# Kernel optimization log

Measured on AMD Instinct MI355X. Metric: run time of the kernel, lower is better.

## Reference

```python
"""Two layers of a parallel-branch hybrid backbone for a diffusion / flow-matching generator over latent tokens.

Each layer is ONE pre-norm adaLN-modulated mixer sub-layer. A single combined input projection of the
modulated RMSNorm output feeds three parallel branches (each with its own SiLU gate path):
  A) FNet-style Fourier mixing: Re(2-D DFT over (positions, group channels)) for 4 channel groups, then a per-group linear map
  B) PoolFormer-style multi-scale pooling: centred windows 2/4/8/16 (cumulative-sum form) minus the token, per-group linear, per-channel scale
  C) bidirectional RetNet retention (chunkwise-recurrent form), 8 heads, multi-scale per-head decay, separate decays per direction
Each branch is projected to D_MODEL, branches are merged by per-channel sigmoid gates (from the same combined projection), then one output projection.
Context tokens are an un-noised prefix passing through the same weights (modulated by c_ctx); they only read context, latent tokens read
context only through the retention scan state carried over from the context scans (Fourier / pooling treat the two as separate sequences).

Inputs:  x (BATCH, SEQ, D_MODEL), c (BATCH, D_MODEL), ctx (BATCH, CTX_LEN, D_MODEL), c_ctx (D_MODEL,), per-layer weights stacked over DEPTH.
Output:  (BATCH, SEQ, D_MODEL) latent stream after the final RMSNorm.
"""
import math
import jax, jax.numpy as jnp
from jax import lax

D_MODEL = 2048
BATCH = 4
SEQ = 4096
DEPTH = 2

CTX_LEN = 256
GRID_W = 64
MIX_WIDTH = D_MODEL
F_GROUPS = 4
F_WIDTH = MIX_WIDTH // 4
F_GDIM = F_WIDTH // F_GROUPS
POOL_WINDOWS = (2, 4, 8, 16)
P_GROUPS = len(POOL_WINDOWS)
P_WIDTH = MIX_WIDTH // 4
P_GDIM = P_WIDTH // P_GROUPS
RET_WIDTH = MIX_WIDTH // 2
RET_HEADS = 8
RET_DK = RET_WIDTH // RET_HEADS
RET_CHUNK = 128
N_BRANCH = 3
ROPE_BASE = 10000.0
EPS = 1e-6

F_X_OFF = 0
F_G_OFF = F_X_OFF + F_WIDTH
P_X_OFF = F_G_OFF + F_WIDTH
P_G_OFF = P_X_OFF + P_WIDTH
R_Q_OFF = P_G_OFF + P_WIDTH
R_K_OFF = R_Q_OFF + RET_WIDTH
R_V_OFF = R_K_OFF + RET_WIDTH
R_G_OFF = R_V_OFF + RET_WIDTH
MG_OFF = R_G_OFF + RET_WIDTH
IN_WIDTH = MG_OFF + N_BRANCH * D_MODEL


def rms_norm(x, g):
    xf = x.astype(jnp.float32)
    y = xf * lax.rsqrt(jnp.mean(xf * xf, axis=-1, keepdims=True) + EPS)
    return (y * g.astype(jnp.float32)).astype(x.dtype)


def head_rms(o):
    return o * lax.rsqrt(jnp.mean(o * o, axis=-1, keepdims=True) + EPS)


def to_heads(u):
    B, N, _ = u.shape
    return u.reshape(B, N, RET_HEADS, RET_DK).transpose(0, 2, 1, 3).astype(jnp.float32)


def rope_axis(x, pos):
    nf = x.shape[-1] // 2
    inv = ROPE_BASE ** (-jnp.arange(nf, dtype=jnp.float32) / nf)
    ang = pos.astype(jnp.float32)[:, None] * inv[None, :]
    cos, sin = jnp.cos(ang), jnp.sin(ang)
    x1, x2 = x[..., :nf], x[..., nf:]
    return jnp.concatenate([x1 * cos - x2 * sin, x1 * sin + x2 * cos], axis=-1)


def rope_2d(x, rows, cols):
    h = x.shape[-1] // 2
    return jnp.concatenate([rope_axis(x[..., :h], rows), rope_axis(x[..., h:], cols)], axis=-1)


def fourier_mix(u, w_fourier):
    B, N, _ = u.shape
    ug = u.astype(jnp.float32).reshape(B, N, F_GROUPS, F_GDIM)
    mixed = jnp.fft.fft2(ug, axes=(1, 3), norm="ortho").real
    y = jnp.einsum("bngc,gcd->bngd", mixed, w_fourier.astype(jnp.float32))
    return y.reshape(B, N, F_WIDTH).astype(u.dtype)


def pool_mix(u, w_pool, pool_scale):
    B, N, _ = u.shape
    uf = u.astype(jnp.float32).reshape(B, N, P_GROUPS, P_GDIM)
    cs = jnp.concatenate([jnp.zeros((B, 1, P_GROUPS, P_GDIM), jnp.float32), jnp.cumsum(uf, axis=1)], axis=1)
    t = jnp.arange(N)
    outs = []
    for g, w in enumerate(POOL_WINDOWS):
        lo = jnp.clip(t - w // 2, 0, N)
        hi = jnp.clip(t + w // 2, 0, N)
        cs_g = cs[:, :, g]
        cnt = (hi - lo).astype(jnp.float32)[None, :, None]
        outs.append((cs_g[:, hi] - cs_g[:, lo]) / cnt - uf[:, :, g])
    pooled = jnp.stack(outs, axis=2)
    y = jnp.einsum("bngc,gcd->bngd", pooled, w_pool.astype(jnp.float32)).reshape(B, N, P_WIDTH)
    return (y * pool_scale.astype(jnp.float32)).astype(u.dtype)


def retention_scan(q, k, v, log_gamma, s0):
    B, H, N, d = q.shape
    C = RET_CHUNK
    nc = N // C
    qc = q.reshape(B, H, nc, C, d)
    kc = k.reshape(B, H, nc, C, d)
    vc = v.reshape(B, H, nc, C, d)
    i = jnp.arange(C, dtype=jnp.float32)
    lg = log_gamma[:, None]
    diff = i[:, None] - i[None, :]
    mask = jnp.where(diff >= 0, jnp.exp(lg[:, :, None] * jnp.maximum(diff, 0.0)), 0.0)
    scores = jnp.einsum("bhnid,bhnjd->bhnij", qc, kc) * mask[None, :, None]
    o_intra = jnp.einsum("bhnij,bhnje->bhnie", scores, vc)
    k_dec = kc * jnp.exp(lg * (C - 1 - i))[None, :, None, :, None]
    kv = jnp.einsum("bhnjd,bhnje->nbhde", k_dec, vc)
    chunk_decay = jnp.exp(log_gamma * C)[None, :, None, None]

    def step(s, kv_n):
        return chunk_decay * s + kv_n, s

    s_final, s_prev = lax.scan(step, s0, kv)
    q_dec = qc * jnp.exp(lg * (i + 1))[None, :, None, :, None]
    o_cross = jnp.einsum("bhnid,nbhde->bhnie", q_dec, s_prev)
    return (o_intra + o_cross).reshape(B, H, N, d), s_final


def retention_final_state(k, v, log_gamma):
    N = k.shape[2]
    w = jnp.exp(log_gamma[:, None] * (N - 1 - jnp.arange(N, dtype=jnp.float32))[None, :])
    return jnp.einsum("bhnd,hn,bhne->bhde", k, w, v)


def hybrid_mixer(h, w_in, w_fourier, w_pool, pool_scale, log_gamma,
                 w_up_fourier, w_up_pool, w_up_ret, w_out, pos, s0_fwd, s0_bwd):
    B, N, _ = h.shape
    proj = h @ w_in
    f_x, f_g = proj[..., F_X_OFF:F_G_OFF], proj[..., F_G_OFF:P_X_OFF]
    p_x, p_g = proj[..., P_X_OFF:P_G_OFF], proj[..., P_G_OFF:R_Q_OFF]
    q = to_heads(proj[..., R_Q_OFF:R_K_OFF]) * (RET_DK ** -0.5)
    k = to_heads(proj[..., R_K_OFF:R_V_OFF])
    v = to_heads(proj[..., R_V_OFF:R_G_OFF])
    r_g = proj[..., R_G_OFF:MG_OFF]
    gate_logits = proj[..., MG_OFF:].reshape(B, N, N_BRANCH, D_MODEL)
    if pos is not None:
        q = rope_2d(q, pos[0], pos[1])
        k = rope_2d(k, pos[0], pos[1])
    y_f = (fourier_mix(f_x, w_fourier) * jax.nn.silu(f_g)) @ w_up_fourier
    y_p = (pool_mix(p_x, w_pool, pool_scale) * jax.nn.silu(p_g)) @ w_up_pool
    o_f, s_f = retention_scan(q, k, v, log_gamma[0], s0_fwd)
    o_b, s_b = retention_scan(jnp.flip(q, 2), jnp.flip(k, 2), jnp.flip(v, 2), log_gamma[1], s0_bwd)
    o = head_rms(o_f + jnp.flip(o_b, 2)).transpose(0, 2, 1, 3).reshape(B, N, RET_WIDTH).astype(h.dtype)
    y_r = (o * jax.nn.silu(r_g)) @ w_up_ret
    g = jax.nn.sigmoid(gate_logits.astype(jnp.float32)).astype(h.dtype)
    merged = g[:, :, 0] * y_f + g[:, :, 1] * y_p + g[:, :, 2] * y_r
    return (merged @ w_out).astype(h.dtype), s_f, s_b


def setup_inputs(seed: int = 0) -> dict:
    key = jax.random.key(seed)
    ks = jax.random.split(key, 20)
    f32 = jnp.float32
    D = D_MODEL

    def nrm(k, shape, scale):
        return jax.random.normal(k, shape, f32) * scale

    base_decay = (5.0 + jnp.arange(RET_HEADS, dtype=f32)) * math.log(2.0)
    return {
        "x": nrm(ks[0], (BATCH, SEQ, D), 1.0),
        "c": nrm(ks[1], (BATCH, D), 1.0),
        "ctx": nrm(ks[2], (BATCH, CTX_LEN, D), 1.0),
        "c_ctx": nrm(ks[3], (D,), 1.0),
        "w_ada": nrm(ks[4], (DEPTH, D, 3 * D), D ** -0.5),
        "b_ada": nrm(ks[5], (DEPTH, 3 * D), 0.01),
        "norm_g": 1.0 + nrm(ks[6], (DEPTH, D), 0.02),
        "w_in": nrm(ks[7], (DEPTH, D, IN_WIDTH), D ** -0.5),
        "w_fourier": nrm(ks[8], (DEPTH, F_GROUPS, F_GDIM, F_GDIM), F_GDIM ** -0.5),
        "w_pool": nrm(ks[9], (DEPTH, P_GROUPS, P_GDIM, P_GDIM), P_GDIM ** -0.5),
        "pool_scale": 1.0 + nrm(ks[10], (DEPTH, P_WIDTH), 0.02),
        "ret_decay_logit": base_decay[None, None, :] + nrm(ks[11], (DEPTH, 2, RET_HEADS), 0.1),
        "w_up_fourier": nrm(ks[12], (DEPTH, F_WIDTH, D), F_WIDTH ** -0.5),
        "w_up_pool": nrm(ks[13], (DEPTH, P_WIDTH, D), P_WIDTH ** -0.5),
        "w_up_ret": nrm(ks[14], (DEPTH, RET_WIDTH, D), RET_WIDTH ** -0.5),
        "w_out": nrm(ks[15], (DEPTH, D, D), D ** -0.5),
        "final_norm_g": 1.0 + nrm(ks[16], (D,), 0.02),
    }


def reference(x, c, ctx, c_ctx, w_ada, b_ada, norm_g, w_in, w_fourier, w_pool, pool_scale,
              ret_decay_logit, w_up_fourier, w_up_pool, w_up_ret, w_out, final_norm_g):
    B, N, _ = x.shape
    ROWS = N // GRID_W
    grid_r, grid_c = jnp.meshgrid(jnp.arange(ROWS), jnp.arange(GRID_W), indexing="ij")
    pos = (grid_r.reshape(-1), grid_c.reshape(-1))
    silu_c = jax.nn.silu(c)
    silu_cc = jax.nn.silu(c_ctx)
    s_zero = jnp.zeros((ctx.shape[0], RET_HEADS, RET_DK, RET_DK), jnp.float32)
    for l in range(DEPTH):
        last = l == DEPTH - 1
        mod = silu_c @ w_ada[l] + b_ada[l]
        shift, scale, gate = jnp.split(mod[:, None, :], 3, axis=-1)
        mod_c = silu_cc @ w_ada[l] + b_ada[l]
        shift_c, scale_c, gate_c = jnp.split(mod_c, 3, axis=-1)
        log_gamma = jax.nn.log_sigmoid(ret_decay_logit[l].astype(jnp.float32))
        h = rms_norm(x, norm_g[l]) * (1.0 + scale) + shift
        hc = rms_norm(ctx, norm_g[l]) * (1.0 + scale_c) + shift_c
        if last:
            kv_c = hc @ w_in[l][:, R_K_OFF:R_G_OFF]
            k_c = to_heads(kv_c[..., :RET_WIDTH])
            v_c = to_heads(kv_c[..., RET_WIDTH:])
            s_f = retention_final_state(k_c, v_c, log_gamma[0])
            s_b = retention_final_state(jnp.flip(k_c, 2), jnp.flip(v_c, 2), log_gamma[1])
        else:
            y_c, s_f, s_b = hybrid_mixer(hc, w_in[l], w_fourier[l], w_pool[l], pool_scale[l], log_gamma,
                                         w_up_fourier[l], w_up_pool[l], w_up_ret[l], w_out[l],
                                         None, s_zero, s_zero)
        y, _, _ = hybrid_mixer(h, w_in[l], w_fourier[l], w_pool[l], pool_scale[l], log_gamma,
                               w_up_fourier[l], w_up_pool[l], w_up_ret[l], w_out[l],
                               pos, s_f, s_b)
        x = x + gate * y
        if not last:
            ctx = ctx + gate_c * y_c
    return rms_norm(x, final_norm_g)
```

## Files before the change

kernel.hip:

```cpp
#include <hip/hip_runtime.h>
#include <hip/hip_cooperative_groups.h>
#include <cstdio>
#include <cstdint>
namespace cg = cooperative_groups;

#define LAS __attribute__((address_space(3)))
typedef unsigned short bf16_t;
typedef short bf16x8 __attribute__((ext_vector_type(8)));
typedef float f32x4 __attribute__((ext_vector_type(4)));
typedef float f32x2 __attribute__((ext_vector_type(2)));
typedef unsigned u32x4 __attribute__((ext_vector_type(4)));
typedef unsigned u32x2 __attribute__((ext_vector_type(2)));

constexpr int D = 2048, NB = 4, SEQ = 4096, CTXL = 256, DEPTH = 2;
constexpr int MLAT = NB * SEQ, MCTX = NB * CTXL, MTOT = MLAT + MCTX;
constexpr int INW = 12288;
constexpr int LDX = 2048 + 64;
constexpr int OFF_FX = 0, OFF_FG = 512, OFF_PX = 1024, OFF_PG = 1536, OFF_Q = 2048, OFF_K = 3072, OFF_V = 4096, OFF_RG = 5120, OFF_MG = 6144;
constexpr int NH = 8, DK = 128, CH = 128;
constexpr int NCH_L = SEQ / CH, NCH_C = CTXL / CH, NCH = NCH_L + NCH_C;
constexpr float EPS = 1e-6f;
constexpr float TWO_PI = 6.283185307179586f;

constexpr size_t MiB = 1u << 20;
constexpr size_t WS_MOD = 0;
constexpr size_t WS_LG = 248 * 1024;
constexpr size_t WS_WCST = 256 * 1024;
constexpr size_t WS_WPT = 512 * 1024;
constexpr size_t WS_A1 = 640 * 1024;
constexpr size_t WS_A3 = 656 * 1024;
constexpr size_t WS_BAR = 704 * 1024;
constexpr size_t WS_WIN = 1 * MiB;
constexpr size_t WS_WUP = 51 * MiB;
constexpr size_t WS_WOUT = 60 * MiB;
constexpr size_t WS_XN = 69 * MiB;
constexpr size_t WS_PROJ = 140 * MiB;
constexpr size_t WS_XFIN = WS_PROJ;
constexpr size_t WS_CTX1 = 548 * MiB;
constexpr size_t WS_KVT = 556 * MiB;
constexpr size_t WS_MERGED = WS_KVT;
constexpr size_t WS_SST = 627 * MiB;
constexpr size_t WS_TP = 695 * MiB;
constexpr size_t WS_END = 730 * MiB;
static_assert(WS_WIN + (size_t)12288 * LDX * 2 <= WS_WUP && WS_WUP + (size_t)2048 * LDX * 2 <= WS_WOUT && WS_WOUT + (size_t)2048 * LDX * 2 <= WS_XN && WS_XN + (size_t)MTOT * LDX * 2 <= WS_PROJ
              && WS_PROJ + (size_t)MTOT * INW * 2 <= WS_CTX1 && WS_MERGED + (size_t)MTOT * LDX * 2 <= WS_SST && WS_KVT + (size_t)32 * 34 * 2 * 16384 * 2 <= WS_SST && WS_SST + (size_t)32 * 34 * 2 * 16384 * 2 <= WS_TP
              && WS_TP + ((size_t)4 * 64 * 512 * 128 + (size_t)4 * 4 * 512 * 128) * 2 <= WS_END, "d_ws map");
constexpr size_t TP_CTX_OFF = (size_t)4 * 64 * 512 * 128;

constexpr int LDS_BYTES = 147456;
constexpr int WGM_IN = 4, WGM_UP = 4, WGM_OUT = 4;

__device__ __forceinline__ unsigned f2bf(float f) { unsigned u = __float_as_uint(f); return (u + 0x7fffu + ((u >> 16) & 1u)) >> 16; }
__device__ __forceinline__ unsigned pk2(float lo, float hi) { return f2bf(lo) | (f2bf(hi) << 16); }
__device__ __forceinline__ float bflo(unsigned w) { return __uint_as_float(w << 16); }
__device__ __forceinline__ float bfhi(unsigned w) { return __uint_as_float(w & 0xffff0000u); }
__device__ __forceinline__ float bf2f(bf16_t b) { return __uint_as_float(((unsigned)b) << 16); }
__device__ __forceinline__ unsigned cvt_pk_bf16(float lo, float hi) { unsigned r; asm volatile("v_cvt_pk_bf16_f32 %0, %1, %2" : "=v"(r) : "v"(lo), "v"(hi)); return r; }
__device__ __forceinline__ float sigmoidf_(float x) { return __builtin_amdgcn_rcpf(1.0f + __expf(-x)); }
__device__ __forceinline__ f32x4 mfma16(bf16x8 a, bf16x8 b, f32x4 c) { return __builtin_amdgcn_mfma_f32_16x16x32_bf16(a, b, c, 0, 0, 0); }
__device__ __forceinline__ bf16x8 as_bf16x8(u32x4 v) { return __builtin_bit_cast(bf16x8, v); }
__device__ __forceinline__ float sin_rev(float r) { return __builtin_amdgcn_sinf(r); }
__device__ __forceinline__ float cos_rev(float r) { return __builtin_amdgcn_cosf(r); }
#define LDS_WAIT() asm volatile("s_waitcnt lgkmcnt(0)" ::: "memory")
__device__ __forceinline__ void unpack8(const u32x4 v, float (&f)[8]) {
    f[0] = bflo(v.x); f[1] = bfhi(v.x); f[2] = bflo(v.y); f[3] = bfhi(v.y); f[4] = bflo(v.z); f[5] = bfhi(v.z); f[6] = bflo(v.w); f[7] = bfhi(v.w);
}
__device__ __forceinline__ u32x4 pack8(const float (&f)[8]) { u32x4 w; w.x = pk2(f[0], f[1]); w.y = pk2(f[2], f[3]); w.z = pk2(f[4], f[5]); w.w = pk2(f[6], f[7]); return w; }

namespace pg8 {
constexpr int BM = 256, BK = 64, HALF = 128, HTB = HALF * BK * 2, STAGE_BYTES = 8 * HTB, NXCD = 8;
__device__ __forceinline__ int lds_byte(int r, int c) { const int st = (r >> 4) * 2 + (c >> 5), rr = r & 15, cc = c & 31, ob = rr * 64 + cc * 2; return st * 1024 + (ob ^ (((ob >> 9) & 1) << 5)); }
__device__ __forceinline__ void stage_rc(int b, int& R, int& C) { const int st = b / 1024, sb = b % 1024, swz = sb ^ (((sb >> 9) & 1) << 5); R = (st >> 1) * 16 + swz / 64; C = (st & 1) * 32 + (swz % 64) / 2; }
__device__ __forceinline__ int perm32(int rho) { const int n = rho >> 4, i = rho & 15; return 8 * (i >> 2) + 4 * n + (i & 3); }

struct Unit { int pm, pn; };
struct Gemm { const bf16_t* A; const bf16_t* Bt; int lda, ldb, M, N, K; };

struct StaticOrder {
    int nM, nN, nwg, G, c, WGM, xpm, xpn, xn;
    __device__ void init(int M, int N, int G_, int c_, int wgm) { nM = M / BM; nN = N / BM; nwg = nM * nN; G = G_; c = c_; WGM = wgm; xn = 0; xpm = 0; xpn = 0; }
    __device__ void add_extra(int pm0, int pn0, int n) { xpm = pm0; xpn = pn0; xn = n; }
    __device__ bool next(int i, Unit& u) const {
        const long L = (long)i * G + c;
        if (L >= nwg) { const int e = (int)(L - nwg); if (e >= xn) return false; u.pm = xpm + (e & 3); u.pn = xpn + (e >> 2); return true; }
        int wgid = (int)L; { const int q = nwg / NXCD, r = nwg % NXCD, xcd = wgid % NXCD, off = wgid / NXCD; wgid = (xcd < r ? xcd * (q + 1) : r * (q + 1) + (xcd - r) * q) + off; }
        const int nig = WGM * nN, gid = wgid / nig, fm = gid * WGM, gsz = (nM - fm) < WGM ? (nM - fm) : WGM;
        u.pm = fm + ((wgid % nig) % gsz); u.pn = (wgid % nig) / gsz; return true;
    }
};

template <class Epi>
__device__ __forceinline__ void gemm_phase(LAS unsigned char* lds, const Gemm g, const StaticOrder& S, const Epi& E) {
    int tid = threadIdx.x; asm volatile("" : "+v"(tid));
    const int wid = __builtin_amdgcn_readfirstlane(tid >> 6), lane = tid & 63, wr = wid >> 2, wc = wid & 3, fr = lane & 15, fq = lane >> 4;
    const int K = g.K, nt = K / BK;
    unsigned voffA[2], voffB[2];
#pragma unroll
    for (int i = 0; i < 2; ++i) { int R, C; stage_rc(tid * 16 + i * 8192, R, C); const int Rb = Epi::PERM ? ((R & ~31) + perm32(R & 31)) : R;
        voffA[i] = (unsigned)(R * g.lda + C) * 2u; voffB[i] = (unsigned)(Rb * g.ldb + C) * 2u; }
    const size_t kstep = (size_t)(BK * 2);
    const size_t hstepA = (size_t)HALF * g.lda * 2, hstepB = (size_t)HALF * g.ldb * 2;
    const size_t tstepA = 2 * hstepA, tstepB = 2 * hstepB;
    const unsigned ldsw = (unsigned)wid * 1024u;
    const int aoff = lds_byte(wr * 64 + fr, fq * 8), boff = lds_byte(wc * 32 + fr, fq * 8);
#define PG8_SA(b, h) (((b) * 2 + (h)) * HTB)
#define PG8_SB(b, h) ((4 + (b) * 2 + (h)) * HTB)
#define PG8_STAGE(bufoff, gbase, voff) do { _Pragma("unroll") for (int _i = 0; _i < 2; ++_i) \
        __builtin_amdgcn_global_load_lds((const unsigned*)((const char*)(gbase) + (voff)[_i]), (LAS unsigned*)(lds + (bufoff) + ldsw + _i * 8192), 16, 0, 0); } while (0)
#define PG8_LDA(dst, b, h) do { _Pragma("unroll") for (int m = 0; m < 4; ++m) _Pragma("unroll") for (int k = 0; k < 2; ++k) dst[m][k] = *(const LAS bf16x8*)(lds + PG8_SA(b, h) + aoff + m * 2048 + k * 1024); } while (0)
#define PG8_LDB(dst, b, h) do { _Pragma("unroll") for (int n = 0; n < 2; ++n) _Pragma("unroll") for (int k = 0; k < 2; ++k) dst[n][k] = *(const LAS bf16x8*)(lds + PG8_SB(b, h) + boff + n * 2048 + k * 1024); } while (0)
#define PG8_MMA(ai, bj, At, Bt) do { __builtin_amdgcn_s_setprio(1); _Pragma("unroll") for (int m = 0; m < 4; ++m) _Pragma("unroll") for (int n = 0; n < 2; ++n) _Pragma("unroll") for (int k = 0; k < 2; ++k) \
        acc[ai][bj][m][n] = __builtin_amdgcn_mfma_f32_16x16x32_bf16(Bt[n][k], At[m][k], acc[ai][bj][m][n], 0, 0, 0); __builtin_amdgcn_s_setprio(0); } while (0)
#define PG8_WAIT_V(n) asm volatile("s_waitcnt vmcnt(" #n ")" ::: "memory")
#define PG8_WAIT_L(n) asm volatile("s_waitcnt lgkmcnt(" #n ")" ::: "memory")
#define PG8_BAR __builtin_amdgcn_s_barrier()
#define PG8_SCHED __builtin_amdgcn_sched_barrier(0)
    Unit cur, nxt; int ui = 0;
    if (!S.next(0, cur)) return;
    f32x4 acc[2][2][4][2];
#pragma unroll
    for (int a = 0; a < 2; ++a)
#pragma unroll
        for (int b = 0; b < 2; ++b)
#pragma unroll
            for (int m = 0; m < 4; ++m)
#pragma unroll
                for (int n = 0; n < 2; ++n) acc[a][b][m][n] = (f32x4){0.f, 0.f, 0.f, 0.f};
    bf16x8 At[4][2], B0[2][2], B1[2][2];
    const char* cA = (const char*)g.A + (size_t)cur.pm * tstepA; const char* cB = (const char*)g.Bt + (size_t)cur.pn * tstepB;
    PG8_STAGE(PG8_SB(0, 0), cB, voffB); PG8_STAGE(PG8_SB(0, 1), cB + hstepB, voffB); PG8_STAGE(PG8_SA(0, 0), cA, voffA); PG8_STAGE(PG8_SA(0, 1), cA + hstepA, voffA);
    if (wr == 1) PG8_BAR;
    PG8_WAIT_V(2); PG8_BAR;
    PG8_STAGE(PG8_SB(1, 0), cB + kstep, voffB); PG8_STAGE(PG8_SA(1, 0), cA + kstep, voffA); PG8_STAGE(PG8_SB(1, 1), cB + hstepB + kstep, voffB);
    PG8_WAIT_V(6); PG8_BAR;
    for (;;) {
        const bool has_next = S.next(ui + 1, nxt);
        const char* nA = has_next ? (const char*)g.A + (size_t)nxt.pm * tstepA : cA; const char* nB = has_next ? (const char*)g.Bt + (size_t)nxt.pn * tstepB : cB;
#pragma unroll 1
        for (int seg = 0; seg < (Epi::MIDK ? 3 : 1); ++seg) {
        const int t0 = Epi::MIDK ? seg * 8 : 0, t1 = Epi::MIDK ? (seg == 2 ? nt : seg * 8 + 8) : nt;
        if constexpr (Epi::MIDK) { if (seg > 0) { PG8_SCHED;
            asm volatile("s_cmp_lg_u32 %0, 0\n\ts_cbranch_scc1 1f\n\ts_barrier\n1:" :: "s"(wr) : "memory", "scc");
            E.mid(acc, cur, t0, wr, wc, fr, fq);
            asm volatile("s_cmp_lg_u32 %0, 1\n\ts_cbranch_scc1 1f\n\ts_barrier\n1:" :: "s"(wr) : "memory", "scc");
            PG8_SCHED; } }
#pragma unroll 1
        for (int t = t0; t < t1; t += 2) {
            const bool last = (t == nt - 2);
            const char* a1 = cA + (size_t)(t + 1) * kstep;
            const char* a2 = last ? nA : cA + (size_t)(t + 2) * kstep; const char* b2 = last ? nB : cB + (size_t)(t + 2) * kstep;
            const char* a3 = a2 + kstep; const char* b3 = b2 + kstep;
            PG8_LDB(B0, 0, 0); PG8_LDB(B1, 0, 1); PG8_SCHED; PG8_LDA(At, 0, 0); PG8_STAGE(PG8_SA(1, 1), a1 + hstepA, voffA);
            PG8_WAIT_V(8); PG8_WAIT_L(0); PG8_BAR; PG8_MMA(0, 0, At, B0); PG8_MMA(0, 1, At, B1); PG8_BAR; PG8_SCHED;
            PG8_LDA(At, 0, 1); PG8_STAGE(PG8_SB(0, 0), b2, voffB); PG8_STAGE(PG8_SB(0, 1), b2 + hstepB, voffB); PG8_STAGE(PG8_SA(0, 0), a2, voffA);
            PG8_WAIT_V(8); PG8_WAIT_L(0); PG8_BAR; PG8_MMA(1, 0, At, B0); PG8_MMA(1, 1, At, B1); PG8_BAR; PG8_SCHED;
            PG8_LDB(B0, 1, 0); PG8_LDB(B1, 1, 1); PG8_SCHED; PG8_LDA(At, 1, 0); PG8_STAGE(PG8_SA(0, 1), a2 + hstepA, voffA);
            PG8_WAIT_V(8); PG8_WAIT_L(0); PG8_BAR; PG8_MMA(0, 0, At, B0); PG8_MMA(0, 1, At, B1); PG8_BAR; PG8_SCHED;
            PG8_LDA(At, 1, 1); PG8_STAGE(PG8_SB(1, 0), b3, voffB); PG8_STAGE(PG8_SB(1, 1), b3 + hstepB, voffB); PG8_STAGE(PG8_SA(1, 0), a3, voffA);
            PG8_WAIT_V(8); PG8_WAIT_L(0); PG8_BAR; PG8_MMA(1, 0, At, B0); PG8_MMA(1, 1, At, B1); PG8_BAR; PG8_SCHED;
        }
        }
        if constexpr (Epi::ALIGN) { if (wr == 0) PG8_BAR; }
        E(acc, cur, wr, wc, fr, fq);
        if (!has_next) break;
#pragma unroll
        for (int a = 0; a < 2; ++a)
#pragma unroll
            for (int b = 0; b < 2; ++b)
#pragma unroll
                for (int m = 0; m < 4; ++m)
#pragma unroll
                    for (int n = 0; n < 2; ++n) acc[a][b][m][n] = (f32x4){0.f, 0.f, 0.f, 0.f};
        cur = nxt; cA = nA; cB = nB; ++ui;
        if constexpr (Epi::ALIGN) { if (wr == 1) PG8_BAR; }
    }
    PG8_WAIT_V(0);
    if constexpr (!Epi::ALIGN) { if (wr == 0) PG8_BAR; }
    PG8_BAR;
#undef PG8_SA
#undef PG8_SB
#undef PG8_STAGE
#undef PG8_LDA
#undef PG8_LDB
#undef PG8_MMA
#undef PG8_WAIT_V
#undef PG8_WAIT_L
#undef PG8_BAR
#undef PG8_SCHED
}

struct EpiInProj {
    static constexpr bool PERM = true, MIDK = false, ALIGN = false;
    bf16_t* O;
    __device__ __forceinline__ void mid(f32x4 (&)[2][2][4][2], const Unit&, int, int, int, int, int) const {}
    __device__ __forceinline__ void operator()(const f32x4 (&acc)[2][2][4][2], const Unit& u, int wr, int wc, int fr, int fq) const {
        const int pn = u.pn;
        int act = 0;
        if (pn >= 24) act = 2; else if ((pn >= 2 && pn < 4) || (pn >= 6 && pn < 8) || (pn >= 20)) act = 1; else if (pn >= 8 && pn < 12) act = 3;
        int row0 = u.pm * BM + wr * 64 + fr, col0 = pn * BM + wc * 32 + 8 * fq; asm volatile("" : "+v"(row0), "+v"(col0));
#pragma unroll
        for (int ai = 0; ai < 2; ++ai)
#pragma unroll
            for (int m = 0; m < 4; ++m) { bf16_t* rowp = O + (size_t)(row0 + ai * HALF + m * 16) * INW + col0;
#pragma unroll
                for (int bj = 0; bj < 2; ++bj) { f32x4 v0 = acc[ai][bj][m][0], v1 = acc[ai][bj][m][1];
                    if (act == 1) {
#pragma unroll
                        for (int j = 0; j < 4; ++j) { v0[j] = v0[j] * sigmoidf_(v0[j]); v1[j] = v1[j] * sigmoidf_(v1[j]); } }
                    else if (act == 2) {
#pragma unroll
                        for (int j = 0; j < 4; ++j) { v0[j] = sigmoidf_(v0[j]); v1[j] = sigmoidf_(v1[j]); } }
                    else if (act == 3) { v0 = v0 * 0.08838834764831845f; v1 = v1 * 0.08838834764831845f; }
                    u32x4 w; w.x = cvt_pk_bf16(v0[0], v0[1]); w.y = cvt_pk_bf16(v0[2], v0[3]); w.z = cvt_pk_bf16(v1[0], v1[1]); w.w = cvt_pk_bf16(v1[2], v1[3]);
                    *(u32x4*)(rowp + bj * HALF) = w; } }
    }
};

struct EpiUp {
    static constexpr bool PERM = true, MIDK = true, ALIGN = true;
    const bf16_t* P;
    bf16_t* O;
    __device__ __forceinline__ void mid(f32x4 (&acc)[2][2][4][2], const Unit& u, int t, int wr, int wc, int fr, int fq) const {
        const int br = (t == 8) ? 0 : 1;
        int row0 = u.pm * BM + wr * 64 + fr, col0 = u.pn * BM + wc * 32 + 8 * fq; asm volatile("" : "+v"(row0), "+v"(col0));
#pragma unroll
        for (int ai = 0; ai < 2; ++ai) {
            u32x4 ga[4][2], gb[4][2];
#pragma unroll
            for (int m = 0; m < 4; ++m) { const bf16_t* gp = P + (size_t)(row0 + ai * HALF + m * 16) * INW + OFF_MG + br * 2048 + col0;
#pragma unroll
                for (int bj = 0; bj < 2; ++bj) { ga[m][bj] = *(const u32x4*)(gp + bj * HALF); gb[m][bj] = *(const u32x4*)(gp + 2048 + bj * HALF); } }
#pragma unroll
            for (int m = 0; m < 4; ++m)
#pragma unroll
                for (int bj = 0; bj < 2; ++bj) { const u32x4 a_ = ga[m][bj], b_ = gb[m][bj];
                    f32x4 r0, r1;
                    r0[0] = bflo(a_.x) * __builtin_amdgcn_rcpf(bflo(b_.x)); r0[1] = bfhi(a_.x) * __builtin_amdgcn_rcpf(bfhi(b_.x));
                    r0[2] = bflo(a_.y) * __builtin_amdgcn_rcpf(bflo(b_.y)); r0[3] = bfhi(a_.y) * __builtin_amdgcn_rcpf(bfhi(b_.y));
                    r1[0] = bflo(a_.z) * __builtin_amdgcn_rcpf(bflo(b_.z)); r1[1] = bfhi(a_.z) * __builtin_amdgcn_rcpf(bfhi(b_.z));
                    r1[2] = bflo(a_.w) * __builtin_amdgcn_rcpf(bflo(b_.w)); r1[3] = bfhi(a_.w) * __builtin_amdgcn_rcpf(bfhi(b_.w));
                    acc[ai][bj][m][0] = acc[ai][bj][m][0] * r0; acc[ai][bj][m][1] = acc[ai][bj][m][1] * r1; }
            asm volatile("" ::: "memory"); }
    }
    __device__ __forceinline__ void operator()(const f32x4 (&acc)[2][2][4][2], const Unit& u, int wr, int wc, int fr, int fq) const {
        int row0 = u.pm * BM + wr * 64 + fr, col0 = u.pn * BM + wc * 32 + 8 * fq; asm volatile("" : "+v"(row0), "+v"(col0));
#pragma unroll
        for (int ai = 0; ai < 2; ++ai) {
            u32x4 gc[4][2];
#pragma unroll
            for (int m = 0; m < 4; ++m) { const bf16_t* gp = P + (size_t)(row0 + ai * HALF + m * 16) * INW + OFF_MG + 2 * 2048 + col0;
#pragma unroll
                for (int bj = 0; bj < 2; ++bj) gc[m][bj] = *(const u32x4*)(gp + bj * HALF); }
#pragma unroll
            for (int m = 0; m < 4; ++m) { bf16_t* rowp = O + (size_t)(row0 + ai * HALF + m * 16) * LDX + col0;
#pragma unroll
                for (int bj = 0; bj < 2; ++bj) { const u32x4 g_ = gc[m][bj];
                    const f32x4 v0 = acc[ai][bj][m][0], v1 = acc[ai][bj][m][1];
                    u32x4 w; w.x = cvt_pk_bf16(v0[0] * bflo(g_.x), v0[1] * bfhi(g_.x)); w.y = cvt_pk_bf16(v0[2] * bflo(g_.y), v0[3] * bfhi(g_.y));
                    w.z = cvt_pk_bf16(v1[0] * bflo(g_.z), v1[1] * bfhi(g_.z)); w.w = cvt_pk_bf16(v1[2] * bflo(g_.w), v1[3] * bfhi(g_.w));
                    *(u32x4*)(rowp + bj * HALF) = w; } }
            asm volatile("" ::: "memory"); }
    }
};

struct EpiOut {
    static constexpr bool PERM = true, MIDK = false, ALIGN = true;
    const float* xold_f32; const bf16_t* xold_b16; bf16_t* xnew_b16; const float* xold_ctx; float* xnew_ctx; const float* mod;
    __device__ __forceinline__ void mid(f32x4 (&)[2][2][4][2], const Unit&, int, int, int, int, int) const {}
    __device__ __forceinline__ void operator()(const f32x4 (&acc)[2][2][4][2], const Unit& u, int wr, int wc, int fr, int fq) const {
        const bool isctx = u.pm >= (MLAT / BM);
        const int mrow = isctx ? 4 : (u.pm >> 4);
        int row0 = u.pm * BM + wr * 64 + fr, col0 = u.pn * BM + wc * 32 + 8 * fq; asm volatile("" : "+v"(row0), "+v"(col0));
        f32x4 gv[2][2];
#pragma unroll
        for (int bj = 0; bj < 2; ++bj)
#pragma unroll
            for (int n = 0; n < 2; ++n) gv[bj][n] = *(const f32x4*)(mod + mrow * 6144 + 4096 + col0 + bj * HALF + n * 4);
        if (isctx) {
            const float* xo = xold_ctx - (size_t)MLAT * D; float* xn = xnew_ctx - (size_t)MLAT * D;
#pragma unroll
            for (int am = 0; am < 4; ++am) {
                const int ai = am >> 1, mb = (am & 1) * 2;
                f32x4 xv[2][2][2];
#pragma unroll
                for (int mm = 0; mm < 2; ++mm) { const size_t off = (size_t)(row0 + ai * HALF + (mb + mm) * 16) * D + col0;
#pragma unroll
                    for (int bj = 0; bj < 2; ++bj)
#pragma unroll
                        for (int n = 0; n < 2; ++n) xv[mm][bj][n] = *(const f32x4*)(xo + off + bj * HALF + n * 4); }
#pragma unroll
                for (int mm = 0; mm < 2; ++mm) { const size_t off = (size_t)(row0 + ai * HALF + (mb + mm) * 16) * D + col0;
#pragma unroll
                    for (int bj = 0; bj < 2; ++bj)
#pragma unroll
                        for (int n = 0; n < 2; ++n) *(f32x4*)(xn + off + bj * HALF + n * 4) = xv[mm][bj][n] + gv[bj][n] * acc[ai][bj][mb + mm][n]; }
                asm volatile("" ::: "memory"); }
        } else if (xold_b16) {
#pragma unroll
            for (int ai = 0; ai < 2; ++ai) {
                u32x4 xb[4][2];
#pragma unroll
                for (int m = 0; m < 4; ++m) { const size_t off = (size_t)(row0 + ai * HALF + m * 16) * D + col0;
#pragma unroll
                    for (int bj = 0; bj < 2; ++bj) xb[m][bj] = *(const u32x4*)(xold_b16 + off + bj * HALF); }
#pragma unroll
                for (int m = 0; m < 4; ++m) { const size_t off = (size_t)(row0 + ai * HALF + m * 16) * D + col0;
#pragma unroll
                    for (int bj = 0; bj < 2; ++bj) { const u32x4 x_ = xb[m][bj]; const f32x4 a0 = acc[ai][bj][m][0], a1 = acc[ai][bj][m][1], g0 = gv[bj][0], g1 = gv[bj][1];
                        u32x4 w; w.x = cvt_pk_bf16(bflo(x_.x) + g0[0] * a0[0], bfhi(x_.x) + g0[1] * a0[1]); w.y = cvt_pk_bf16(bflo(x_.y) + g0[2] * a0[2], bfhi(x_.y) + g0[3] * a0[3]);
                        w.z = cvt_pk_bf16(bflo(x_.z) + g1[0] * a1[0], bfhi(x_.z) + g1[1] * a1[1]); w.w = cvt_pk_bf16(bflo(x_.w) + g1[2] * a1[2], bfhi(x_.w) + g1[3] * a1[3]);
                        *(u32x4*)(xnew_b16 + off + bj * HALF) = w; } }
                asm volatile("" ::: "memory"); }
        } else {
#pragma unroll
            for (int am = 0; am < 4; ++am) {
                const int ai = am >> 1, mb = (am & 1) * 2;
                f32x4 xv[2][2][2];
#pragma unroll
                for (int mm = 0; mm < 2; ++mm) { const size_t off = (size_t)(row0 + ai * HALF + (mb + mm) * 16) * D + col0;
#pragma unroll
                    for (int bj = 0; bj < 2; ++bj)
#pragma unroll
                        for (int n = 0; n < 2; ++n) xv[mm][bj][n] = *(const f32x4*)(xold_f32 + off + bj * HALF + n * 4); }
#pragma unroll
                for (int mm = 0; mm < 2; ++mm) { const size_t off = (size_t)(row0 + ai * HALF + (mb + mm) * 16) * D + col0;
#pragma unroll
                    for (int bj = 0; bj < 2; ++bj) { const f32x4 v0 = xv[mm][bj][0] + gv[bj][0] * acc[ai][bj][mb + mm][0], v1 = xv[mm][bj][1] + gv[bj][1] * acc[ai][bj][mb + mm][1];
                        u32x4 w; w.x = cvt_pk_bf16(v0[0], v0[1]); w.y = cvt_pk_bf16(v0[2], v0[3]); w.z = cvt_pk_bf16(v1[0], v1[1]); w.w = cvt_pk_bf16(v1[2], v1[3]);
                        *(u32x4*)(xnew_b16 + off + bj * HALF) = w; } }
                asm volatile("" ::: "memory"); }
        }
    }
};
}

struct Args {
    const float* x; const float* c; const float* ctx; const float* c_ctx; const float* w_ada; const float* b_ada; const float* norm_g; const float* w_in;
    const float* w_fourier; const float* w_pool; const float* pool_scale; const float* decay_logit; const float* w_up_f; const float* w_up_p; const float* w_up_r;
    const float* w_out; const float* final_g; float* out; unsigned char* ws;
    int ph_lo, ph_hi;
};

struct Frame {
    LAS unsigned char* lds; int tid, lane, wave, G, bid;
};

__device__ __forceinline__ void transpose_item(const float* W, int N, bf16_t* WT, int ldo, int koff, LAS float* scr, int item, int lane) {
    const int nblk = N / 64, kb = item / nblk, nb = item % nblk, k0 = 64 * kb, n0 = 64 * nb;
    float wv[64];
// ... 100 lines not shown
        float v[4][8]; float s = 0.f;
#pragma unroll
        for (int j = 0; j < 4; ++j) { unpack8(nx[j], v[j]);
#pragma unroll
            for (int e = 0; e < 8; ++e) s += v[j][e] * v[j][e]; }
        const int m2 = m + NGW;
        if (m2 < MLAT) {
#pragma unroll
            for (int j = 0; j < 4; ++j) nx[j] = *(const u32x4*)(xb + (size_t)m2 * D + (j * 64 + F.lane) * 8); }
#pragma unroll
        for (int o = 1; o < 64; o <<= 1) s += __shfl_xor(s, o);
        const float r = 1.0f / sqrtf(s * (1.0f / D) + EPS);
#pragma unroll
        for (int j = 0; j < 4; ++j) { const int col = (j * 64 + F.lane) * 8; float h[8];
#pragma unroll
            for (int hh = 0; hh < 2; ++hh) { const f32x4 g = *(const f32x4*)(ng + col + 4 * hh), sh = *(const f32x4*)(MOD + mrow * 6144 + col + 4 * hh), sc = *(const f32x4*)(MOD + mrow * 6144 + 2048 + col + 4 * hh);
#pragma unroll
                for (int e = 0; e < 4; ++e) h[4 * hh + e] = (v[j][4 * hh + e] * r) * g[e] * (sc[e] + 1.0f) + sh[e]; }
            *(u32x4*)(XN + (size_t)m * LDX + col) = pack8(h); }
    }
}
__device__ __forceinline__ void prenorm(const Args& a, const Frame& F, int l, int m_lo) {
    const int gw = m_lo + F.bid * 8 + F.wave, NGW = F.G * 8;
    const float* MOD = (const float*)(a.ws + WS_MOD) + (size_t)l * 5 * 6144;
    const float* xl = (l == 0) ? a.x : a.out; const float* xc = (l == 0) ? a.ctx : (const float*)(a.ws + WS_CTX1);
    const float* ng = a.norm_g + (size_t)l * D;
    bf16_t* XN = (bf16_t*)(a.ws + WS_XN);
    f32x4 v[8], nx[8];
    if (gw < MTOT) { const f32x4* xr = (const f32x4*)(gw >= MLAT ? xc + (size_t)(gw - MLAT) * D : xl + (size_t)gw * D) + F.lane;
#pragma unroll
        for (int j = 0; j < 8; ++j) nx[j] = xr[64 * j]; }
    for (int m = gw; m < MTOT; m += NGW) {
        const bool isctx = m >= MLAT; const int mrow = isctx ? 4 : (m >> 12);
#pragma unroll
        for (int j = 0; j < 8; ++j) v[j] = nx[j];
        const int m2 = m + NGW;
        if (m2 < MTOT) { const f32x4* xr = (const f32x4*)(m2 >= MLAT ? xc + (size_t)(m2 - MLAT) * D : xl + (size_t)m2 * D) + F.lane;
#pragma unroll
            for (int j = 0; j < 8; ++j) nx[j] = xr[64 * j]; }
        float s = 0.f;
#pragma unroll
        for (int j = 0; j < 8; ++j) s += (v[j].x * v[j].x + v[j].y * v[j].y) + (v[j].z * v[j].z + v[j].w * v[j].w);
#pragma unroll
        for (int o = 1; o < 64; o <<= 1) s += __shfl_xor(s, o);
        const float r = 1.0f / sqrtf(s * (1.0f / D) + EPS);
        const f32x4* gp = (const f32x4*)ng + F.lane; const f32x4* shp = (const f32x4*)(MOD + mrow * 6144) + F.lane; const f32x4* scp = (const f32x4*)(MOD + mrow * 6144 + 2048) + F.lane;
        u32x2* o8 = (u32x2*)(XN + (size_t)m * LDX) + F.lane;
#pragma unroll
        for (int j = 0; j < 8; ++j) { const f32x4 g = gp[64 * j], sh = shp[64 * j], sc = scp[64 * j];
            const f32x4 h = (v[j] * r) * g * (sc + 1.0f) + sh;
            u32x2 w; w.x = pk2(h.x, h.y); w.y = pk2(h.z, h.w); o8[64 * j] = w; }
    }
}

constexpr int LDP = 136;
__device__ __forceinline__ void chunk_decode(int it, int& b, int& h, int& cc, int& rowbase, bool& is_lat, int& posbase) {
    const int bh = it / NCH; cc = it % NCH; b = bh >> 3; h = bh & 7;
    if (cc < NCH_C) { is_lat = false; rowbase = MLAT + b * CTXL + cc * CH; posbase = cc * CH; }
    else { is_lat = true; rowbase = b * SEQ + (cc - NCH_C) * CH; posbase = (cc - NCH_C) * CH; }
}
__device__ __forceinline__ void load_vt(const bf16_t* proj, int rowbase, int h, LAS bf16_t* VT, int tid) {
#pragma unroll
    for (int q = 0; q < 4; ++q) { const int u = tid + q * 512, j = u & 127, e8 = (u >> 7) * 8;
        const u32x4 v = *(const u32x4*)(proj + (size_t)(rowbase + j) * INW + OFF_V + h * DK + e8);
        LAS bf16_t* p = VT + e8 * LDP + j;
        p[0 * LDP] = (bf16_t)(v.x & 0xffff); p[1 * LDP] = (bf16_t)(v.x >> 16); p[2 * LDP] = (bf16_t)(v.y & 0xffff); p[3 * LDP] = (bf16_t)(v.y >> 16);
        p[4 * LDP] = (bf16_t)(v.z & 0xffff); p[5 * LDP] = (bf16_t)(v.z >> 16); p[6 * LDP] = (bf16_t)(v.w & 0xffff); p[7 * LDP] = (bf16_t)(v.w >> 16); }
}

__device__ __forceinline__ void kv_phase(const Args& a, const Frame& F, int l, bool norope = false) {
    bf16_t* proj = (bf16_t*)(a.ws + WS_PROJ); bf16_t* KVT = (bf16_t*)(a.ws + WS_KVT); const float* LG = (const float*)(a.ws + WS_LG) + l * 16;
    LAS bf16_t* KFT = (LAS bf16_t*)F.lds; LAS bf16_t* KBT = KFT + 128 * LDP; LAS bf16_t* VT = KBT + 128 * LDP;
    const int fr = F.lane & 15, fq = F.lane >> 4;
    for (int it = F.bid; it < 32 * NCH; it += F.G) {
        int b, h, cc, rowbase, posbase; bool is_lat; chunk_decode(it, b, h, cc, rowbase, is_lat, posbase);
        if (norope) is_lat = false;
        const float lgf = LG[h], lgb = LG[8 + h];
        u32x4 kx1[2], kx2[2], qx1[2], qx2[2], vreg[4];
#pragma unroll
        for (int q = 0; q < 2; ++q) { const int u = F.tid + q * 512, j = u & 127, sub = u >> 7, base = (sub >> 2) * 64, i0 = (sub & 3) * 8;
            const bf16_t* kp = proj + (size_t)(rowbase + j) * INW + OFF_K + h * DK + base + i0; kx1[q] = *(const u32x4*)kp; kx2[q] = *(const u32x4*)(kp + 32);
            if (is_lat) { const bf16_t* qp = proj + (size_t)(rowbase + j) * INW + OFF_Q + h * DK + base + i0; qx1[q] = *(const u32x4*)qp; qx2[q] = *(const u32x4*)(qp + 32); } }
#pragma unroll
        for (int q = 0; q < 4; ++q) { const int u = F.tid + q * 512, j = u & 127, e8 = (u >> 7) * 8; vreg[q] = *(const u32x4*)(proj + (size_t)(rowbase + j) * INW + OFF_V + h * DK + e8); }
#pragma unroll
        for (int q = 0; q < 2; ++q) {
            const int u = F.tid + q * 512, j = u & 127, sub = u >> 7, base = (sub >> 2) * 64, i0 = (sub & 3) * 8;
            const int n = posbase + j; const float pos = (float)(base == 0 ? (n >> 6) : (n & 63));
            float cs[8], sn[8];
#pragma unroll
            for (int e = 0; e < 8; ++e) { const float inv = exp2f(-(float)(i0 + e) * (13.287712379549449f / 32.0f)); float rev = pos * inv * 0.15915494309189535f; rev -= floorf(rev);
                cs[e] = is_lat ? cos_rev(rev) : 1.0f; sn[e] = is_lat ? sin_rev(rev) : 0.0f; }
            bf16_t* kp = proj + (size_t)(rowbase + j) * INW + OFF_K + h * DK + base + i0;
            float x1[8], x2[8], o1[8], o2[8];
            unpack8(kx1[q], x1); unpack8(kx2[q], x2);
#pragma unroll
            for (int e = 0; e < 8; ++e) { o1[e] = x1[e] * cs[e] - x2[e] * sn[e]; o2[e] = x1[e] * sn[e] + x2[e] * cs[e]; }
            if (is_lat) { *(u32x4*)kp = pack8(o1); *(u32x4*)(kp + 32) = pack8(o2); }
            const float wf = __expf(lgf * (float)(CH - 1 - j)), wb = __expf(lgb * (float)j);
#pragma unroll
            for (int e = 0; e < 8; ++e) {
                KFT[(base + i0 + e) * LDP + j] = (bf16_t)f2bf(o1[e] * wf); KFT[(base + 32 + i0 + e) * LDP + j] = (bf16_t)f2bf(o2[e] * wf);
                KBT[(base + i0 + e) * LDP + j] = (bf16_t)f2bf(o1[e] * wb); KBT[(base + 32 + i0 + e) * LDP + j] = (bf16_t)f2bf(o2[e] * wb); }
            if (is_lat) {
                bf16_t* qp = proj + (size_t)(rowbase + j) * INW + OFF_Q + h * DK + base + i0;
                unpack8(qx1[q], x1); unpack8(qx2[q], x2);
#pragma unroll
                for (int e = 0; e < 8; ++e) { o1[e] = x1[e] * cs[e] - x2[e] * sn[e]; o2[e] = x1[e] * sn[e] + x2[e] * cs[e]; }
                *(u32x4*)qp = pack8(o1); *(u32x4*)(qp + 32) = pack8(o2);
            }
        }
#pragma unroll
        for (int q = 0; q < 4; ++q) { const int u = F.tid + q * 512, j = u & 127, e8 = (u >> 7) * 8; const u32x4 v = vreg[q];
            LAS bf16_t* p = VT + e8 * LDP + j;
            p[0 * LDP] = (bf16_t)(v.x & 0xffff); p[1 * LDP] = (bf16_t)(v.x >> 16); p[2 * LDP] = (bf16_t)(v.y & 0xffff); p[3 * LDP] = (bf16_t)(v.y >> 16);
            p[4 * LDP] = (bf16_t)(v.z & 0xffff); p[5 * LDP] = (bf16_t)(v.z >> 16); p[6 * LDP] = (bf16_t)(v.w & 0xffff); p[7 * LDP] = (bf16_t)(v.w >> 16); }
        __syncthreads();
        const int dt = F.wave;
#pragma unroll
        for (int dir = 0; dir < 2; ++dir) {
            const LAS bf16_t* T = dir ? KBT : KFT;
            bf16x8 af[4];
#pragma unroll
            for (int ks = 0; ks < 4; ++ks) af[ks] = *(const LAS bf16x8*)(T + (dt * 16 + fr) * LDP + ks * 32 + fq * 8);
            bf16_t* dst = KVT + ((size_t)it * 2 + dir) * 16384;
#pragma unroll
            for (int et = 0; et < 8; ++et) { f32x4 acc = (f32x4){0.f, 0.f, 0.f, 0.f};
#pragma unroll
                for (int ks = 0; ks < 4; ++ks) { const bf16x8 bv = *(const LAS bf16x8*)(VT + (et * 16 + fr) * LDP + ks * 32 + fq * 8); acc = mfma16(af[ks], bv, acc); }
                u32x2 w; w.x = pk2(acc[0], acc[1]); w.y = pk2(acc[2], acc[3]);
                *(u32x2*)(dst + (et * 16 + fr) * 128 + dt * 16 + fq * 4) = w; }
        }
        __syncthreads();
    }
}

__device__ __forceinline__ void fourier1(const Args& a, const Frame& F, int l) {
    const bf16_t* proj = (const bf16_t*)(a.ws + WS_PROJ); const bf16_t* A1 = (const bf16_t*)(a.ws + WS_A1); bf16_t* TP = (bf16_t*)(a.ws + WS_TP);
    const int fr = F.lane & 15, fq = F.lane >> 4, w = F.wave;
    LAS bf16_t* XS = (LAS bf16_t*)F.lds;
    {
        bf16x8 af[8][2];
#pragma unroll
        for (int t = 0; t < 8; ++t)
#pragma unroll
            for (int ks = 0; ks < 2; ++ks) af[t][ks] = *(const bf16x8*)(A1 + (t * 16 + fr) * 64 + ks * 32 + fq * 8);
        for (int it = F.bid; it < 256; it += F.G) {
            const int cblk = it & 15, nb = (it >> 4) & 3, b = it >> 6;
            u32x4 xr[8];
#pragma unroll
            for (int q = 0; q < 8; ++q) { const int u = F.tid + q * 512, row = u >> 2, ch = u & 3, aa = row >> 4, n2l = row & 15;
                xr[q] = *(const u32x4*)(proj + (size_t)(b * SEQ + 64 * aa + nb * 16 + n2l) * INW + OFF_FX + cblk * 32 + ch * 8); }
#pragma unroll
            for (int q = 0; q < 8; ++q) { const int u = F.tid + q * 512, row = u >> 2, ch = u & 3; *(LAS u32x4*)(XS + row * 40 + ch * 8) = xr[q]; }
            __syncthreads();
            const int n2 = nb * 16 + fr;
            float tcs[4][4], tsn[4][4];
#pragma unroll
            for (int t = 0; t < 4; ++t)
#pragma unroll
                for (int r = 0; r < 4; ++r) { const int m1 = t * 16 + fq * 4 + r; const float rev = (float)((m1 * n2) & 4095) * (1.0f / 4096.0f); tcs[t][r] = cos_rev(rev) * (1.0f / 64.0f); tsn[t][r] = sin_rev(rev) * (1.0f / 64.0f); }
#pragma unroll 1
            for (int cl = 0; cl < 4; ++cl) {
                const int c = w * 4 + cl;
                bf16x8 bfrag[2];
#pragma unroll
                for (int ks = 0; ks < 2; ++ks)
#pragma unroll
                    for (int jj = 0; jj < 8; ++jj) bfrag[ks][jj] = (short)XS[((ks * 32 + fq * 8 + jj) * 16 + fr) * 40 + c];
                f32x4 acc[8];
#pragma unroll
                for (int t = 0; t < 8; ++t) { acc[t] = (f32x4){0.f, 0.f, 0.f, 0.f};
#pragma unroll
                    for (int ks = 0; ks < 2; ++ks) acc[t] = mfma16(af[t][ks], bfrag[ks], acc[t]); }
                const int cg_ = cblk * 32 + c;
#pragma unroll
                for (int t = 0; t < 4; ++t)
#pragma unroll
                    for (int r = 0; r < 4; ++r) { const int m1 = t * 16 + fq * 4 + r; const float tr = acc[t][r], ti = acc[t + 4][r];
                        *(unsigned*)(TP + ((size_t)(b * 64 + m1) * 512 + cg_) * 128 + 2 * n2) = pk2(tr * tcs[t][r] + ti * tsn[t][r], ti * tcs[t][r] - tr * tsn[t][r]); }
            }
            __syncthreads();
        }
    }
    if (l == 0) {
        const int gt = F.bid * 512 + F.tid, NT = F.G * 512;
        for (int o = gt; o < 4 * 4 * 64 * 512; o += NT) {
            const int c = o & 511, n2 = (o >> 9) & 63, m1 = (o >> 15) & 3, b = o >> 17;
            float tr = 0.f, ti = 0.f;
#pragma unroll
            for (int aa = 0; aa < 4; ++aa) { const float x = bf2f(proj[(size_t)(MLAT + b * CTXL + 64 * aa + n2) * INW + OFF_FX + c]); const float rev = (float)((m1 * aa) & 3) * 0.25f;
                tr += x * cos_rev(rev); ti -= x * sin_rev(rev); }
            const float rev = (float)((m1 * n2) & 255) * (1.0f / 256.0f); const float cs = cos_rev(rev), sn = sin_rev(rev);
            const float tr2 = (tr * cs + ti * sn) * (1.0f / 16.0f), ti2 = (ti * cs - tr * sn) * (1.0f / 16.0f);
            *(unsigned*)(TP + TP_CTX_OFF + ((size_t)(b * 4 + m1) * 512 + c) * 128 + 2 * n2) = pk2(tr2, ti2);
        }
    }
}

template <int G>
__device__ __forceinline__ void pool_item(const bf16_t* proj, const LAS bf16_t* WPL, const LAS bf16_t* ROWS, bf16_t* AB, const float* psc, int row0, int t, int N, int tl, int fr, int fq) {
    constexpr int half = 1 << G;
    const int lo = max(t - half, 0), hi = min(t + half, N); const float rc = 1.0f / (float)(hi - lo);
    bf16x8 af[4];
#pragma unroll
    for (int ks = 0; ks < 4; ++ks) {
        const LAS bf16_t* cp = ROWS + (tl - half) * LDP + ks * 32 + fq * 8;
        float s[8], me[8], f[8];
#pragma unroll
        for (int e = 0; e < 8; ++e) s[e] = 0.f;
#pragma unroll
        for (int dd = 0; dd < 2 * half; ++dd) { unpack8(*(const LAS u32x4*)(cp + dd * LDP), f);
#pragma unroll
            for (int e = 0; e < 8; ++e) s[e] += f[e]; }
// ... 459 lines not shown
```

Baseline: 2.912 ms.

## Use LDS transpose reads for V in retention KV and unify GEMM barrier alignment

The retention chunk-state kernel now stores V row-major into a swizzled LDS layout with 16-byte writes and reads it back with ds_read_b64_tr_b16 transpose loads. This replaces the scalar 2-byte transposed LDS stores. The forward and backward direction MFMAs share each B fragment in a single loop, so V is read from LDS once per tile instead of twice. Separately, the GEMM epilogue barrier alignment is applied to every epilogue type, which drops the per-epilogue ALIGN flag and may add a barrier to the input-projection path.

```diff
diff --git a/kernel.hip b/kernel.hip
--- a/kernel.hip
+++ b/kernel.hip
@@ -66,6 +66,13 @@
     f[0] = bflo(v.x); f[1] = bfhi(v.x); f[2] = bflo(v.y); f[3] = bfhi(v.y); f[4] = bflo(v.z); f[5] = bfhi(v.z); f[6] = bflo(v.w); f[7] = bfhi(v.w);
 }
 __device__ __forceinline__ u32x4 pack8(const float (&f)[8]) { u32x4 w; w.x = pk2(f[0], f[1]); w.y = pk2(f[2], f[3]); w.z = pk2(f[4], f[5]); w.w = pk2(f[6], f[7]); return w; }
+__device__ __forceinline__ unsigned off_b(unsigned row, unsigned ch) { return 256u * row + 16u * (ch ^ (((row & 3) << 2) | ((row >> 2) & 3))); }
+__device__ __forceinline__ unsigned tr_addr(unsigned base_row, unsigned c, unsigned lane) { const unsigned q = (lane & 15) >> 2, p = lane & 3; return off_b(base_row + q, 2 * c + (p >> 1)) + 8 * (p & 1); }
+__device__ __forceinline__ void tr_read8(unsigned a0, unsigned a1, u32x2 (&r)[2][4]) {
+    asm volatile("ds_read_b64_tr_b16 %0, %8\n\tds_read_b64_tr_b16 %1, %8 offset:8192\n\tds_read_b64_tr_b16 %2, %8 offset:16384\n\tds_read_b64_tr_b16 %3, %8 offset:24576\n\t"
+                 "ds_read_b64_tr_b16 %4, %9\n\tds_read_b64_tr_b16 %5, %9 offset:8192\n\tds_read_b64_tr_b16 %6, %9 offset:16384\n\tds_read_b64_tr_b16 %7, %9 offset:24576\n\ts_waitcnt lgkmcnt(0)"
+                 : "=&v"(r[0][0]), "=&v"(r[0][1]), "=&v"(r[0][2]), "=&v"(r[0][3]), "=&v"(r[1][0]), "=&v"(r[1][1]), "=&v"(r[1][2]), "=&v"(r[1][3]) : "v"(a0), "v"(a1) : "memory");
+}
 
 namespace pg8 {
 constexpr int BM = 256, BK = 64, HALF = 128, HTB = HALF * BK * 2, STAGE_BYTES = 8 * HTB, NXCD = 8;
@@ -160,7 +167,7 @@
             PG8_WAIT_V(8); PG8_WAIT_L(0); PG8_BAR; PG8_MMA(1, 0, At, B0); PG8_MMA(1, 1, At, B1); PG8_BAR; PG8_SCHED;
         }
         }
-        if constexpr (Epi::ALIGN) { if (wr == 0) PG8_BAR; }
+        if (wr == 0) PG8_BAR;
         E(acc, cur, wr, wc, fr, fq);
         if (!has_next) break;
 #pragma unroll
@@ -172,10 +179,9 @@
 #pragma unroll
                     for (int n = 0; n < 2; ++n) acc[a][b][m][n] = (f32x4){0.f, 0.f, 0.f, 0.f};
         cur = nxt; cA = nA; cB = nB; ++ui;
-        if constexpr (Epi::ALIGN) { if (wr == 1) PG8_BAR; }
+        if (wr == 1) PG8_BAR;
     }
     PG8_WAIT_V(0);
-    if constexpr (!Epi::ALIGN) { if (wr == 0) PG8_BAR; }
     PG8_BAR;
 #undef PG8_SA
 #undef PG8_SB
@@ -190,7 +196,7 @@
 }
 
 struct EpiInProj {
-    static constexpr bool PERM = true, MIDK = false, ALIGN = false;
+    static constexpr bool PERM = true, MIDK = false;
     bf16_t* O;
     __device__ __forceinline__ void mid(f32x4 (&)[2][2][4][2], const Unit&, int, int, int, int, int) const {}
     __device__ __forceinline__ void operator()(const f32x4 (&acc)[2][2][4][2], const Unit& u, int wr, int wc, int fr, int fq) const {
@@ -217,7 +223,7 @@
 };
 
 struct EpiUp {
-    static constexpr bool PERM = true, MIDK = true, ALIGN = true;
+    static constexpr bool PERM = true, MIDK = true;
     const bf16_t* P;
     bf16_t* O;
     __device__ __forceinline__ void mid(f32x4 (&acc)[2][2][4][2], const Unit& u, int t, int wr, int wc, int fr, int fq) const {
@@ -264,7 +270,7 @@
 };
 
 struct EpiOut {
-    static constexpr bool PERM = true, MIDK = false, ALIGN = true;
+    static constexpr bool PERM = true, MIDK = false;
     const float* xold_f32; const bf16_t* xold_b16; bf16_t* xnew_b16; const float* xold_ctx; float* xnew_ctx; const float* mod;
     __device__ __forceinline__ void mid(f32x4 (&)[2][2][4][2], const Unit&, int, int, int, int, int) const {}
     __device__ __forceinline__ void operator()(const f32x4 (&acc)[2][2][4][2], const Unit& u, int wr, int wc, int fr, int fq) const {
@@ -531,7 +537,7 @@
             const bf16_t* kp = proj + (size_t)(rowbase + j) * INW + OFF_K + h * DK + base + i0; kx1[q] = *(const u32x4*)kp; kx2[q] = *(const u32x4*)(kp + 32);
             if (is_lat) { const bf16_t* qp = proj + (size_t)(rowbase + j) * INW + OFF_Q + h * DK + base + i0; qx1[q] = *(const u32x4*)qp; qx2[q] = *(const u32x4*)(qp + 32); } }
 #pragma unroll
-        for (int q = 0; q < 4; ++q) { const int u = F.tid + q * 512, j = u & 127, e8 = (u >> 7) * 8; vreg[q] = *(const u32x4*)(proj + (size_t)(rowbase + j) * INW + OFF_V + h * DK + e8); }
+        for (int q = 0; q < 4; ++q) { const int u = F.tid + q * 512, vr = u >> 4, vc = u & 15; vreg[q] = *(const u32x4*)(proj + (size_t)(rowbase + vr) * INW + OFF_V + h * DK + vc * 8); }
 #pragma unroll
         for (int q = 0; q < 2; ++q) {
             const int u = F.tid + q * 512, j = u & 127, sub = u >> 7, base = (sub >> 2) * 64, i0 = (sub & 3) * 8;
@@ -560,25 +566,24 @@
             }
         }
 #pragma unroll
-        for (int q = 0; q < 4; ++q) { const int u = F.tid + q * 512, j = u & 127, e8 = (u >> 7) * 8; const u32x4 v = vreg[q];
-            LAS bf16_t* p = VT + e8 * LDP + j;
-            p[0 * LDP] = (bf16_t)(v.x & 0xffff); p[1 * LDP] = (bf16_t)(v.x >> 16); p[2 * LDP] = (bf16_t)(v.y & 0xffff); p[3 * LDP] = (bf16_t)(v.y >> 16);
-            p[4 * LDP] = (bf16_t)(v.z & 0xffff); p[5 * LDP] = (bf16_t)(v.z >> 16); p[6 * LDP] = (bf16_t)(v.w & 0xffff); p[7 * LDP] = (bf16_t)(v.w >> 16); }
+        for (int q = 0; q < 4; ++q) { const int u = F.tid + q * 512, vr = u >> 4, vc = u & 15; *(LAS u32x4*)((LAS unsigned char*)VT + off_b(vr, vc)) = vreg[q]; }
         __syncthreads();
         const int dt = F.wave;
-#pragma unroll
-        for (int dir = 0; dir < 2; ++dir) {
-            const LAS bf16_t* T = dir ? KBT : KFT;
-            bf16x8 af[4];
-#pragma unroll
-            for (int ks = 0; ks < 4; ++ks) af[ks] = *(const LAS bf16x8*)(T + (dt * 16 + fr) * LDP + ks * 32 + fq * 8);
-            bf16_t* dst = KVT + ((size_t)it * 2 + dir) * 16384;
-#pragma unroll
-            for (int et = 0; et < 8; ++et) { f32x4 acc = (f32x4){0.f, 0.f, 0.f, 0.f};
-#pragma unroll
-                for (int ks = 0; ks < 4; ++ks) { const bf16x8 bv = *(const LAS bf16x8*)(VT + (et * 16 + fr) * LDP + ks * 32 + fq * 8); acc = mfma16(af[ks], bv, acc); }
-                u32x2 w; w.x = pk2(acc[0], acc[1]); w.y = pk2(acc[2], acc[3]);
-                *(u32x2*)(dst + (et * 16 + fr) * 128 + dt * 16 + fq * 4) = w; }
+        bf16x8 aff[4], afb[4];
+#pragma unroll
+        for (int ks = 0; ks < 4; ++ks) { aff[ks] = *(const LAS bf16x8*)(KFT + (dt * 16 + fr) * LDP + ks * 32 + fq * 8); afb[ks] = *(const LAS bf16x8*)(KBT + (dt * 16 + fr) * LDP + ks * 32 + fq * 8); }
+        const unsigned vbase = (unsigned)(unsigned long)VT;
+        bf16_t* dstf = KVT + (size_t)it * 2 * 16384; bf16_t* dstb = dstf + 16384;
+#pragma unroll
+        for (int et = 0; et < 8; ++et) {
+            u32x2 r[2][4];
+            tr_read8(vbase + tr_addr(8 * fq, et, F.lane), vbase + tr_addr(8 * fq + 4, et, F.lane), r);
+            f32x4 accf = (f32x4){0.f, 0.f, 0.f, 0.f}, accb = (f32x4){0.f, 0.f, 0.f, 0.f};
+#pragma unroll
+            for (int ks = 0; ks < 4; ++ks) { u32x4 bw; bw.x = r[0][ks].x; bw.y = r[0][ks].y; bw.z = r[1][ks].x; bw.w = r[1][ks].y; const bf16x8 bv = as_bf16x8(bw);
+                accf = mfma16(aff[ks], bv, accf); accb = mfma16(afb[ks], bv, accb); }
+            u32x2 wf; wf.x = pk2(accf[0], accf[1]); wf.y = pk2(accf[2], accf[3]); *(u32x2*)(dstf + (et * 16 + fr) * 128 + dt * 16 + fq * 4) = wf;
+            u32x2 wb; wb.x = pk2(accb[0], accb[1]); wb.y = pk2(accb[2], accb[3]); *(u32x2*)(dstb + (et * 16 + fr) * 128 + dt * 16 + fq * 4) = wb;
         }
         __syncthreads();
     }
```

Result: no change. 2.900 ms (-0.4%).
